# Kernel optimization log

Hardware: AMD Instinct MI355X
Metric: run time of the kernel (lower is better)

## Reference

```python
import math
import jax
import jax.numpy as jnp
from jax import lax


D_MODEL = 2048
BATCH = 2
SEQ = 16384
DEPTH = 2

GRID_W = 64
CTX_LEN = 256
N_EVEN = (DEPTH + 1) // 2
N_ODD = DEPTH // 2
NORM_EPS = 1e-6
DIFF_HEADS = 8
DIFF_QK_DIM = 64
DIFF_V_DIM = 2 * DIFF_QK_DIM
DIFF_SCALE = DIFF_QK_DIM ** -0.5
A_WIDTH = DIFF_HEADS * DIFF_V_DIM
Q_COLS = DIFF_HEADS * 2 * DIFF_QK_DIM
ROPE_THETA = 10000.0
ROPE_AXIS_DIM = DIFF_QK_DIM // 2
Q_BLOCK = 128
SUBLN_EPS = 1e-5
SGU_GROUPS = 8
SGU_CHUNK = 128
SGU_CH = 128
B_WIDTH = SGU_GROUPS * SGU_CH
LN_EPS = 1e-5
EVEN_SPLITS = (Q_COLS, 2 * Q_COLS, 2 * Q_COLS + A_WIDTH, 2 * Q_COLS + A_WIDTH + B_WIDTH)
EVEN_IN = 2 * Q_COLS + A_WIDTH + 2 * B_WIDTH
EVEN_OUT = A_WIDTH + B_WIDTH
HYENA_ORDER = 2
HYENA_WIDTH = D_MODEL
SHORT_CONV = 3
FILTER_EMB = 33
FILTER_BANDS = (FILTER_EMB - 1) // 2
FILTER_HIDDEN = 64
DECAY_TARGET = 1e-2
FAST_DECAY_PCT = 0.3
SLOW_DECAY_PCT = 1.5
MAX_DECAY = math.log(DECAY_TARGET) / FAST_DECAY_PCT
MIN_DECAY = math.log(DECAY_TARGET) / SLOW_DECAY_PCT
D_FF = ((8 * D_MODEL + 3 * 256 - 1) // (3 * 256)) * 256


def rms_norm(x, g, eps=NORM_EPS):
    x32 = x.astype(jnp.float32)
    y = x32 * lax.rsqrt(jnp.mean(x32 * x32, axis=-1, keepdims=True) + eps)
    return (y * g.astype(jnp.float32)).astype(x.dtype)


def layer_norm(x, g, b, eps=LN_EPS):
    x32 = x.astype(jnp.float32)
    mu = jnp.mean(x32, axis=-1, keepdims=True)
    var = jnp.mean(jnp.square(x32 - mu), axis=-1, keepdims=True)
    y = (x32 - mu) * lax.rsqrt(var + eps)
    return (y * g.astype(jnp.float32) + b.astype(jnp.float32)).astype(x.dtype)


def adaln(cond, w, b):
    m = jax.nn.silu(cond) @ w + b
    parts = jnp.split(m, 6, axis=-1)
    if m.ndim == 2:
        parts = [p[:, None, :] for p in parts]
    return parts


def modulate(h, shift, scale):
    return h * (1.0 + scale) + shift


def swiglu(h, w_gate, w_up, w_down):
    return (jax.nn.silu(h @ w_gate) * (h @ w_up)) @ w_down


def axial_rope_tables(n_tokens):
    rows = n_tokens // GRID_W
    row = jnp.repeat(jnp.arange(rows), GRID_W).astype(jnp.float32)
    col = jnp.tile(jnp.arange(GRID_W), rows).astype(jnp.float32)
    inv = 1.0 / (ROPE_THETA ** (jnp.arange(0, ROPE_AXIS_DIM, 2, dtype=jnp.float32) / ROPE_AXIS_DIM))
    ang_r = row[:, None] * inv
    ang_c = col[:, None] * inv
    return (jnp.cos(ang_r), jnp.sin(ang_r), jnp.cos(ang_c), jnp.sin(ang_c))


def _rotate(x, cos, sin):
    x1, x2 = jnp.split(x, 2, axis=-1)
    return jnp.concatenate([x1 * cos - x2 * sin, x2 * cos + x1 * sin], axis=-1)


def apply_axial_rope(x, tables):
    cr, sr, cc, sc = [t[None, :, None, None, :].astype(x.dtype) for t in tables]
    xr, xc = x[..., :ROPE_AXIS_DIM], x[..., ROPE_AXIS_DIM:]
    return jnp.concatenate([_rotate(xr, cr, sr), _rotate(xc, cc, sc)], axis=-1)


def diff_attend(q, k, v, lam):
    s = jnp.einsum('bqhmd,bkhmd->bhmqk', q, k).astype(jnp.float32) * DIFF_SCALE
    p = jax.nn.softmax(s, axis=-1)
    w = (p[:, :, 0] - lam * p[:, :, 1]).astype(v.dtype)
    return jnp.einsum('bhqk,bkhe->bqhe', w, v)


def diff_attention_blocked(q, k, v, lam):
    b, s = q.shape[0], q.shape[1]
    nblk = s // Q_BLOCK
    qb = q.reshape(b, nblk, Q_BLOCK, DIFF_HEADS, 2, DIFF_QK_DIM).swapaxes(0, 1)
    ob = lax.map(lambda qq: diff_attend(qq, k, v, lam), qb)
    return ob.swapaxes(0, 1).reshape(b, s, DIFF_HEADS, DIFF_V_DIM)


def diff_post(o, subln_g, lam_init):
    b, l = o.shape[0], o.shape[1]
    o = rms_norm(o, subln_g, eps=SUBLN_EPS) * (1.0 - lam_init)
    return o.reshape(b, l, A_WIDTH)


def spatial_gating(u, vg, norm_g, norm_b, w_s, b_s):
    b, l = u.shape[0], u.shape[1]
    n = l // SGU_CHUNK
    vv = layer_norm(vg.reshape(b, n, SGU_CHUNK, SGU_GROUPS, SGU_CH), norm_g, norm_b)
    mixed = jnp.einsum('gpq,bnqgc->bnpgc', w_s, vv) + b_s.T[:, :, None]
    return u * mixed.reshape(b, l, B_WIDTH)


def even_mixer(h_ctx, h_lat, w_in, w_out, lam_params, subln_g, sgu_norm_g, sgu_norm_b, sgu_w, sgu_b, layer_idx, need_ctx):
    lam_init = 0.8 - 0.6 * math.exp(-0.3 * layer_idx)
    lp = lam_params.astype(jnp.float32)
    lam = jnp.exp(jnp.sum(lp[0] * lp[1])) - jnp.exp(jnp.sum(lp[2] * lp[3])) + lam_init
    b, s = h_lat.shape[0], h_lat.shape[1]
    n_ctx = h_ctx.shape[1]
    q_l, k_l, v_l, u_l, g_l = jnp.split(h_lat @ w_in, EVEN_SPLITS, axis=-1)
    rope = axial_rope_tables(s)
    q_l = apply_axial_rope(q_l.reshape(b, s, DIFF_HEADS, 2, DIFF_QK_DIM), rope)
    k_l = apply_axial_rope(k_l.reshape(b, s, DIFF_HEADS, 2, DIFF_QK_DIM), rope)
    v_l = v_l.reshape(b, s, DIFF_HEADS, DIFF_V_DIM)
    if need_ctx:
        q_c, k_c, v_c, u_c, g_c = jnp.split(h_ctx @ w_in, EVEN_SPLITS, axis=-1)
    else:
        k_c, v_c = jnp.split(h_ctx @ w_in[:, Q_COLS:2 * Q_COLS + A_WIDTH], [Q_COLS], axis=-1)
    k_c = k_c.reshape(b, n_ctx, DIFF_HEADS, 2, DIFF_QK_DIM)
    v_c = v_c.reshape(b, n_ctx, DIFF_HEADS, DIFF_V_DIM)
    k_all = jnp.concatenate([k_c, k_l], axis=1)
    v_all = jnp.concatenate([v_c, v_l], axis=1)
    a_l = diff_post(diff_attention_blocked(q_l, k_all, v_all, lam), subln_g, lam_init)
    s_l = spatial_gating(jax.nn.gelu(u_l), jax.nn.gelu(g_l), sgu_norm_g, sgu_norm_b, sgu_w, sgu_b)
    y_lat = jnp.concatenate([a_l, s_l], axis=-1) @ w_out
    y_ctx = None
    if need_ctx:
        q_c = q_c.reshape(b, n_ctx, DIFF_HEADS, 2, DIFF_QK_DIM)
        a_c = diff_post(diff_attend(q_c, k_c, v_c, lam), subln_g, lam_init)
        s_c = spatial_gating(jax.nn.gelu(u_c), jax.nn.gelu(g_c), sgu_norm_g, sgu_norm_b, sgu_w, sgu_b)
        y_ctx = jnp.concatenate([a_c, s_c], axis=-1) @ w_out
    return y_ctx, y_lat


def short_conv(z, w, b):
    l = z.shape[1]
    half = SHORT_CONV // 2
    zp = jnp.pad(z, ((0, 0), (half, half), (0, 0)))
    y = b
    for j in range(SHORT_CONV):
        y = y + zp[:, j:j + l] * w[j]
    return y


def hyena_filters(l, w1, b1, w2, b2, w3, b3, freq, w4):
    f32 = jnp.float32
    t = jnp.linspace(0.0, 1.0, l, dtype=f32)[:, None]
    w = 2.0 * math.pi * jnp.arange(l, dtype=f32)[:, None] / l
    f = jnp.linspace(1e-4, FILTER_BANDS - 1, FILTER_BANDS, dtype=f32)[None, :]
    feats = jnp.concatenate([t, jnp.cos(f * w), -jnp.sin(f * w)], axis=-1)
    fr = freq.astype(f32)
    h = jnp.sin(fr[0] * (feats @ w1.astype(f32) + b1.astype(f32)))
    h = jnp.sin(fr[1] * (h @ w2.astype(f32) + b2.astype(f32)))
    h = jnp.sin(fr[2] * (h @ w3.astype(f32) + b3.astype(f32)))
    h = (h @ w4.astype(f32)).reshape(l, HYENA_ORDER, 2, HYENA_WIDTH)
    deltas = jnp.abs(jnp.linspace(MIN_DECAY, MAX_DECAY, HYENA_WIDTH, dtype=f32))
    h = h * jnp.exp(-t * deltas)[:, None, None, :]
    fwd, bwd = h[:, :, 0], h[:, :, 1]
    k2 = jnp.concatenate([fwd, jnp.zeros((1, HYENA_ORDER, HYENA_WIDTH), f32), bwd[1:][::-1]], axis=0)
    k2 = k2 / jnp.sum(jnp.abs(k2), axis=0, keepdims=True)
    return jnp.fft.rfft(k2, axis=0)


def fft_conv(z, kf):
    l = z.shape[1]
    zf = jnp.fft.rfft(z.astype(jnp.float32), n=2 * l, axis=1)
    y = jnp.fft.irfft(zf * kf[None], n=2 * l, axis=1)[:, :l]
    return y.astype(z.dtype)


def hyena_mixer(h, w_in, conv_w, conv_b, fw1, fb1, fw2, fb2, fw3, fb3, ffreq, fw4, fbias, w_out):
    l = h.shape[1]
    v, x1, x2 = jnp.split(short_conv(h @ w_in, conv_w, conv_b), 3, axis=-1)
    kf = hyena_filters(l, fw1, fb1, fw2, fb2, fw3, fb3, ffreq, fw4)
    y = v
    for n, gate in enumerate((x1, x2)):
        y = gate * (fft_conv(y, kf[:, n]) + y * fbias[n])
    return y @ w_out


def setup_inputs(seed: int = 0) -> dict:
    key = jax.random.key(seed)
    ks = iter(jax.random.split(key, 40))
    f32 = jnp.float32

    def nrm(shape, scale):
        return jax.random.normal(next(ks), shape, f32) * scale

    D = D_MODEL
    return {
        'x': nrm((BATCH, SEQ, D), 1.0),
        'c': nrm((BATCH, D), 1.0),
        'ctx': nrm((BATCH, CTX_LEN, D), 1.0),
        'c_ctx': nrm((D,), 1.0),
        'ada_w': nrm((DEPTH, D, 6 * D), 0.5 * D ** -0.5),
        'ada_b': nrm((DEPTH, 6 * D), 0.01),
        'norm1': 1.0 + nrm((DEPTH, D), 0.02),
        'norm2': 1.0 + nrm((DEPTH, D), 0.02),
        'ffn_w_gate': nrm((DEPTH, D, D_FF), D ** -0.5),
        'ffn_w_up': nrm((DEPTH, D, D_FF), D ** -0.5),
        'ffn_w_down': nrm((DEPTH, D_FF, D), D_FF ** -0.5),
        'e_w_in': nrm((N_EVEN, D, EVEN_IN), D ** -0.5),
        'e_w_out': nrm((N_EVEN, EVEN_OUT, D), EVEN_OUT ** -0.5),
        'e_lambda': nrm((N_EVEN, 4, DIFF_QK_DIM), 0.1),
        'e_subln': 1.0 + nrm((N_EVEN, DIFF_V_DIM), 0.02),
        'e_sgu_norm_g': 1.0 + nrm((N_EVEN, SGU_GROUPS, SGU_CH), 0.02),
        'e_sgu_norm_b': nrm((N_EVEN, SGU_GROUPS, SGU_CH), 0.02),
        'e_sgu_w': nrm((N_EVEN, SGU_GROUPS, SGU_CHUNK, SGU_CHUNK), SGU_CHUNK ** -0.5),
        'e_sgu_b': 1.0 + nrm((N_EVEN, SGU_GROUPS, SGU_CHUNK), 0.02),
        'o_w_in': nrm((N_ODD, D, 3 * HYENA_WIDTH), D ** -0.5),
        'o_conv_w': nrm((N_ODD, SHORT_CONV, 3 * HYENA_WIDTH), SHORT_CONV ** -0.5),
        'o_conv_b': nrm((N_ODD, 3 * HYENA_WIDTH), 0.02),
        'o_filt_w1': nrm((N_ODD, FILTER_EMB, FILTER_HIDDEN), FILTER_EMB ** -0.5),
        'o_filt_b1': nrm((N_ODD, FILTER_HIDDEN), 0.02),
        'o_filt_w2': nrm((N_ODD, FILTER_HIDDEN, FILTER_HIDDEN), FILTER_HIDDEN ** -0.5),
        'o_filt_b2': nrm((N_ODD, FILTER_HIDDEN), 0.02),
        'o_filt_w3': nrm((N_ODD, FILTER_HIDDEN, FILTER_HIDDEN), FILTER_HIDDEN ** -0.5),
        'o_filt_b3': nrm((N_ODD, FILTER_HIDDEN), 0.02),
        'o_filt_freq': 1.0 + nrm((N_ODD, 3, FILTER_HIDDEN), 0.02),
        'o_filt_w4': nrm((N_ODD, FILTER_HIDDEN, HYENA_ORDER * 2 * HYENA_WIDTH), FILTER_HIDDEN ** -0.5),
        'o_filt_bias': nrm((N_ODD, HYENA_ORDER, HYENA_WIDTH), 0.5),
        'o_w_out': nrm((N_ODD, HYENA_WIDTH, D), HYENA_WIDTH ** -0.5),
        'final_norm': 1.0 + nrm((D,), 0.02),
# ... rest of the reference not shown
```

## Files before the change

kernel.hip:

```cpp
#include <hip/hip_runtime.h>
#include <hip/hip_cooperative_groups.h>
#include <cstdio>
#include <cstdint>
namespace cg = cooperative_groups;
#ifndef N_LAUNCH_MODE
#define N_LAUNCH_MODE 1
#endif
constexpr int DM = 2048, SEQ = 16384, NB = 2, MLAT = NB * SEQ  , NCTX = 256, MCTX = NB * NCTX  , MALL = MLAT + MCTX  ;
constexpr int DFF = 5632, EVEN_IN = 5120, HY_IN = 6144;
constexpr float MIN_DECAY_F = -3.0701134573253945f, MAX_DECAY_F = -15.350567286626973f;
__device__ __forceinline__ int opaque_tid() { int t = threadIdx.x; asm volatile("" : "+v"(t)); return t; }
namespace pg8 {
#define PG8_LAS __attribute__((address_space(3)))
typedef unsigned short bf16_t;
typedef short bf16x8 __attribute__((ext_vector_type(8)));
typedef float f32x4 __attribute__((ext_vector_type(4)));
typedef unsigned u32x4 __attribute__((ext_vector_type(4)));
constexpr int BM = 256, BK = 64, HALF = 128, HTB = HALF * BK * 2  , STAGE_BYTES = 8 * HTB, NXCD = 8, WGM = 8;

__host__ __device__ __forceinline__ int lds_byte(int r, int c) { const int st = (r >> 4) * 2 + (c >> 5), rr = r & 15, cc = c & 31, ob = rr * 64 + cc * 2; return st * 1024 + (ob ^ (((ob >> 9) & 1) << 5)); }
__host__ __device__ __forceinline__ void stage_rc(int b, int& R, int& C) { const int st = b / 1024, sb = b % 1024, swz = sb ^ (((sb >> 9) & 1) << 5); R = (st >> 1) * 16 + swz / 64; C = (st & 1) * 32 + (swz % 64) / 2; }
__host__ __device__ __forceinline__ int perm32(int rho) { const int n = rho >> 4, i = rho & 15; return 8 * (i >> 2) + 4 * n + (i & 3); }

struct Unit { int pm, pn; };
// ... 327 lines not shown
    asm volatile("s_waitcnt vmcnt(0) lgkmcnt(0)" ::: "memory");
    const int c = lane & 7;
#pragma unroll
    for (int j = 0; j < 4; ++j) { const int n = (lane >> 3) + 8 * j; const LAS float* s = scr + (8 * c) * 33 + n;
        u32x4 o; o.x = pk2(s[0 * 33], s[1 * 33]); o.y = pk2(s[2 * 33], s[3 * 33]); o.z = pk2(s[4 * 33], s[5 * 33]); o.w = pk2(s[6 * 33], s[7 * 33]);
        *(u32x4*)(WT + (size_t)(dst_row0 + n) * K + k0 + 8 * c) = o; }
    asm volatile("s_waitcnt lgkmcnt(0)" ::: "memory");
}
template <int MAP> __device__ __forceinline__ void transpose_matrix(const float* W, int K, int N, bf16* WT, LAS float* scr, int gw, int NGW, int lane) {
    const int nblk = N / 32, nitems = (K / 64) * nblk;
    for (int it = gw; it < nitems; it += NGW) {
        const int kb = it / nblk, nb = it % nblk, n0 = nb * 32; int d = n0;
        if (MAP == 1) d = n0 < 1024 ? n0 + 2048 : (n0 < 3072 ? n0 - 1024 : n0);
        if (MAP == 2) d = 256 * (n0 >> 7) + (n0 & 127);
        if (MAP == 3) d = 256 * (n0 >> 7) + 128 + (n0 & 127);
        transpose_item(W, K, N, WT, d, scr, kb * 64, n0, lane);
    }
}
__device__ __forceinline__ void p0_prologue(const LArgs& a, LAS unsigned char* lds) {
    const int tid = opaque_tid(), lane = tid & 63, wid = tid >> 6;
    const int gw = blockIdx.x * NWAVES + wid, NGW = gridDim.x * NWAVES;
    unsigned char* ws = a.ws;
    LAS float* scr = (LAS float*)(lds + wid * 16384);
    {
        float* mods = (float*)(ws + WS_MODS);
        for (int it = gw; it < 3072; it += NGW) {
            const int layer = it / 1536, r = it % 1536, cc = r >> 3, kc = r & 7, col = cc * 64 + lane;
            const float* w = a.in(I_ADAW) + (size_t)layer * 2048 * 12288 + (size_t)(kc * 256) * 12288 + col;
            const float* c0 = a.in(I_C) + kc * 256; const float* c1 = c0 + 2048; const float* c2 = a.in(I_CCTX) + kc * 256;
            float a0 = 0.f, a1 = 0.f, a2 = 0.f;
#pragma unroll 8
            for (int k = 0; k < 256; ++k) { const float wv = w[(size_t)k * 12288]; a0 += pg8::silu_f(c0[k]) * wv; a1 += pg8::silu_f(c1[k]) * wv; a2 += pg8::silu_f(c2[k]) * wv; }
            if (kc == 0) { const float bb = a.in(I_ADAB)[layer * 12288 + col]; a0 += bb; a1 += bb; a2 += bb; }
            float* m = mods + (size_t)layer * 3 * 12288 + col;
            atomicAdd(m, a0); atomicAdd(m + 12288, a1); atomicAdd(m + 2 * 12288, a2);
        }
    }
    transpose_matrix<1>(a.in(I_EWIN), 2048, EVEN_IN, (bf16*)(ws + WS_WIN), scr, gw, NGW, lane);
    transpose_matrix<0>(a.in(I_EWOUT), 2048, 2048, (bf16*)(ws + WS_WOUT0), scr, gw, NGW, lane);
    transpose_matrix<0>(a.in(I_OWIN), 2048, HY_IN, (bf16*)(ws + WS_OIN), scr, gw, NGW, lane);
    transpose_matrix<0>(a.in(I_OWOUT), 2048, 2048, (bf16*)(ws + WS_OOUT), scr, gw, NGW, lane);
    for (int l = 0; l < 2; ++l) {
        bf16* gu = (bf16*)(ws + (l ? WS_WGU1 : WS_WGU0)); bf16* dn = (bf16*)(ws + (l ? WS_WD1 : WS_WD0));
        transpose_matrix<2>(a.in(I_FG) + (size_t)l * 2048 * DFF, 2048, DFF, gu, scr, gw, NGW, lane);
        transpose_matrix<3>(a.in(I_FU) + (size_t)l * 2048 * DFF, 2048, DFF, gu, scr, gw, NGW, lane);
        transpose_matrix<0>(a.in(I_FD) + (size_t)l * 2048 * DFF, DFF, 2048, dn, scr, gw, NGW, lane);
    }
    {
        bf16* W4X = (bf16*)(ws + WS_W4X); const float* w4 = a.in(I_FW4);
        for (int e = blockIdx.x * NTHR + tid; e < 64 * 8192; e += gridDim.x * NTHR) {
            const int k = e >> 13, col = e & 8191; const float w = w4[e]; const unsigned hi = f2bf(w); const unsigned lo = f2bf(w - bf2f(hi));
            bf16* o = W4X + (size_t)col * 256 + k; o[0] = (bf16)hi; o[64] = (bf16)hi; o[128] = (bf16)lo; o[192] = (bf16)lo;
        }
    }
    {
        bf16* H3X = (bf16*)(ws + WS_H3X);
        const float* w1 = a.in(I_FW1); const float* w2 = a.in(I_FW2); const float* w3 = a.in(I_FW3);
        const float b1 = a.in(I_FB1)[lane], b2 = a.in(I_FB2)[lane], b3 = a.in(I_FB3)[lane];
        const float fr0 = a.in(I_FFREQ)[lane] * 0.15915494309189535f, fr1 = a.in(I_FFREQ)[64 + lane] * 0.15915494309189535f, fr2 = a.in(I_FFREQ)[128 + lane] * 0.15915494309189535f;
        float w1c[33], w2c[64], w3c[64];
#pragma unroll
        for (int f = 0; f < 33; ++f) w1c[f] = w1[f * 64 + lane];
#pragma unroll
        for (int k = 0; k < 64; ++k) { w2c[k] = w2[k * 64 + lane]; w3c[k] = w3[k * 64 + lane]; }
        for (int pos = gw; pos < SEQ; pos += NGW) {
            float feat = 0.f;
            { const int bidx = (lane >= 17) ? lane - 17 : lane - 1; const float fb = 1e-4f + (float)(bidx < 0 ? 0 : bidx) * ((15.f - 1e-4f) / 15.f);
              double rv = (double)fb * (double)pos * (1.0 / 16384.0); rv -= __builtin_floor(rv); const float rf = (float)rv;
              if (lane == 0) feat = (float)pos * (1.f / 16383.f); else if (lane <= 16) feat = __builtin_amdgcn_cosf(rf); else if (lane <= 32) feat = -__builtin_amdgcn_sinf(rf); }
            float acc = b1;
#pragma unroll
            for (int f = 0; f < 33; ++f) acc += __builtin_bit_cast(float, __builtin_amdgcn_readlane(__builtin_bit_cast(int, feat), f)) * w1c[f];
            float h = __builtin_amdgcn_sinf(__builtin_amdgcn_fractf(fr0 * acc));
            acc = b2;
#pragma unroll
            for (int k = 0; k < 64; ++k) acc += __builtin_bit_cast(float, __builtin_amdgcn_readlane(__builtin_bit_cast(int, h), k)) * w2c[k];
            h = __builtin_amdgcn_sinf(__builtin_amdgcn_fractf(fr1 * acc));
            acc = b3;
#pragma unroll
            for (int k = 0; k < 64; ++k) acc += __builtin_bit_cast(float, __builtin_amdgcn_readlane(__builtin_bit_cast(int, h), k)) * w3c[k];
            h = __builtin_amdgcn_sinf(__builtin_amdgcn_fractf(fr2 * acc));
            const unsigned hi = f2bf(h), lo = f2bf(h - bf2f(hi));
            bf16* o = H3X + (size_t)pos * 256 + lane; o[0] = (bf16)hi; o[64] = (bf16)lo; o[128] = (bf16)hi; o[192] = (bf16)lo;
        }
    }
}

template <int SRC> __device__ __forceinline__ void prenorm_rows(const LArgs& a, int nrows, const float* nw, const float* mods_layer, int shift_part, bf16* dst) {
    const int tid = opaque_tid(), lane = tid & 63, wid = tid >> 6, gw = blockIdx.x * NWAVES + wid, NGW = gridDim.x * NWAVES;
    for (int chunk = gw; chunk < nrows / 16; chunk += NGW) {
        const int row0 = chunk * 16; const float* src0; int cond;
        if (SRC == 0) { if (row0 < MCTX) { src0 = a.in(I_CTX) + (size_t)row0 * DM; cond = 2; } else { src0 = a.in(I_X) + (size_t)(row0 - MCTX) * DM; cond = (row0 - MCTX) >> 14; } }
        else { src0 = (const float*)(a.ws + WS_X) + (size_t)row0 * DM; cond = row0 >> 14; }
        const float* sh = mods_layer + (size_t)cond * 12288 + shift_part * 2048; const float* sc = sh + 2048;
        f32x4 cs[8], sv[8];
#pragma unroll
        for (int j = 0; j < 8; ++j) { const int col = 4 * lane + 256 * j; cs[j] = *(const f32x4*)(nw + col) * (*(const f32x4*)(sc + col) + 1.f); sv[j] = *(const f32x4*)(sh + col); }
#pragma unroll 2
        for (int r = 0; r < 16; ++r) {
            const float* src = src0 + (size_t)r * DM; f32x4 v[8]; float ss = 0.f;
#pragma unroll
            for (int j = 0; j < 8; ++j) { v[j] = *(const f32x4*)(src + 4 * lane + 256 * j); ss += (v[j].x * v[j].x + v[j].y * v[j].y) + (v[j].z * v[j].z + v[j].w * v[j].w); }
            const float rn = 1.f / sqrtf(wave_sum(ss) * (1.f / DM) + 1e-6f);
#pragma unroll
            for (int j = 0; j < 8; ++j) { const int col = 4 * lane + 256 * j; const f32x4 o = v[j] * rn * cs[j] + sv[j]; u32x2 pq; pq.x = pk2(o.x, o.y); pq.y = pk2(o.z, o.w); *(u32x2*)(dst + (size_t)(row0 + r) * DM + col) = pq; }
        }
    }
}
__device__ __forceinline__ void final_norm_rows(const LArgs& a) {
    const int tid = opaque_tid(), lane = tid & 63, wid = tid >> 6, gw = blockIdx.x * NWAVES + wid, NGW = gridDim.x * NWAVES;
    const float* nw = a.in(I_FNORM);
    f32x4 cs[8];
#pragma unroll
    for (int j = 0; j < 8; ++j) cs[j] = *(const f32x4*)(nw + 4 * lane + 256 * j);
    for (int chunk = gw; chunk < MLAT / 16; chunk += NGW) {
#pragma unroll 2
        for (int r = 0; r < 16; ++r) {
            const int row = chunk * 16 + r; const float* src = (const float*)(a.ws + WS_X) + (size_t)row * DM; f32x4 v[8]; float ss = 0.f;
#pragma unroll
            for (int j = 0; j < 8; ++j) { v[j] = *(const f32x4*)(src + 4 * lane + 256 * j); ss += (v[j].x * v[j].x + v[j].y * v[j].y) + (v[j].z * v[j].z + v[j].w * v[j].w); }
            const float rn = 1.f / sqrtf(wave_sum(ss) * (1.f / DM) + 1e-6f);
#pragma unroll
            for (int j = 0; j < 8; ++j) { const int col = 4 * lane + 256 * j; *(f32x4*)(a.out + (size_t)row * DM + col) = v[j] * rn * cs[j]; }
        }
    }
}

__device__ __forceinline__ void attn_phase(const LArgs& a, LAS unsigned char* lds) {
    const int tid = opaque_tid(), lane = tid & 63, wid = tid >> 6, pr = wid >> 1, mp = wid & 1, r32 = lane & 31, hi = lane >> 5;
    const bf16* Qg = (const bf16*)(a.ws + WS_Q); const bf16* Kg = (const bf16*)(a.ws + WS_K); const bf16* Vt = (const bf16*)(a.ws + WS_VT);
    bf16* act = (bf16*)(a.ws + WS_H);
    float lam;
    { const float* lp = a.in(I_ELAM); const float v = wave_sum(lp[lane] * lp[64 + lane]), w = wave_sum(lp[128 + lane] * lp[192 + lane]); lam = __expf(v) - __expf(w) + 0.2f; }
    constexpr int KROW = 272, VROW = 144, KBUF = 64 * KROW, VBUF = 128 * VROW, NT = 260;
    const int xaddr = (lane ^ 32) << 2;
    const int kappa = (r32 & 16) | ((r32 & 4) << 1) | ((r32 & 8) >> 1) | (r32 & 3);
    const int krow_t = tid >> 4, kch = tid & 15, vrow_t = tid >> 3, vch = tid & 7;
    const float* subln = a.in(I_ESUBLN);
    for (int u = blockIdx.x; u < 2048; u += gridDim.x) {
        const int bh = u >> 7, qb = u & 127, b = bh >> 3, h = bh & 7;
        const bf16* Qp = Qg + (size_t)(b * SEQ + qb * 128 + pr * 32 + r32) * 1024 + h * 128 + mp * 64 + hi * 8;
        bf16x8 qf[4];
#pragma unroll
        for (int ks = 0; ks < 4; ++ks) qf[ks] = *(const bf16x8*)(Qp + ks * 16);
        f32x16 o[4];
#pragma unroll
        for (int d = 0; d < 4; ++d)
#pragma unroll
            for (int r = 0; r < 16; ++r) o[d][r] = 0.f;
        float mrun = -1e30f, lrun = 0.f;
        const bf16* kgp = Kg + (size_t)krow_t * 1024 + h * 128 + kch * 8;
        const bf16* vgp = Vt + (size_t)(h * 128 + vrow_t) * MALL + vch * 8;
        u32x4 kreg[2], vreg[2];
#define ATT_LOAD(K0, K1, V0, V1, j) do { const int kb0_ = (j) < 4 ? b * NCTX + (j) * 64 : MCTX + b * SEQ + ((j) - 4) * 64; \
            K0 = *(const u32x4*)(kgp + (size_t)kb0_ * 1024); K1 = *(const u32x4*)(kgp + (size_t)(kb0_ + 32) * 1024); \
            V0 = *(const u32x4*)(vgp + kb0_); V1 = *(const u32x4*)(vgp + (size_t)64 * MALL + kb0_); } while (0)
#define ATT_STORE(K0, K1, V0, V1, kbuf, vbuf) do { LAS unsigned char* kb_ = lds + (kbuf) * KBUF; LAS unsigned char* vb_ = lds + 2 * KBUF + (vbuf) * VBUF; \
            *(LAS u32x4*)(kb_ + krow_t * KROW + kch * 16) = K0; *(LAS u32x4*)(kb_ + (krow_t + 32) * KROW + kch * 16) = K1; \
            *(LAS u32x4*)(vb_ + vrow_t * VROW + vch * 16) = V0; *(LAS u32x4*)(vb_ + (vrow_t + 64) * VROW + vch * 16) = V1; } while (0)
#define ATT_PV(vbuf) do { const LAS unsigned char* vb_ = lds + 2 * KBUF + (vbuf) * VBUF; \
            _Pragma("unroll") for (int kstep = 0; kstep < 4; ++kstep) { const bf16x8 pf = __builtin_bit_cast(bf16x8, pw[kstep]); \
                _Pragma("unroll") for (int d = 0; d < 4; ++d) { const bf16x8 vf = *(const LAS bf16x8*)(vb_ + (32 * d + r32) * VROW + kstep * 32 + hi * 16); \
                    o[d] = __builtin_amdgcn_mfma_f32_32x32x16_bf16(vf, pf, o[d], 0, 0, 0); } } } while (0)
#define ATT_BAR() asm volatile("s_waitcnt lgkmcnt(0)\n\ts_barrier" ::: "memory")
        const bool late = wid >= 4;
        u32x4 pw[4];
#pragma unroll
        for (int i = 0; i < 4; ++i) pw[i] = (u32x4){0u, 0u, 0u, 0u};
        u32x4 ka0, ka1, va0, va1, kb0, kb1, vb0, vb1;
        ATT_LOAD(ka0, ka1, va0, va1, 0); ATT_STORE(ka0, ka1, va0, va1, 0, 0); ATT_LOAD(ka0, ka1, va0, va1, 1); __syncthreads();
        int vprev = 2, vcur = 0, vnext = 1;
#define ATT_TILE(j, SK0, SK1, SV0, SV1, LK0, LK1, LV0, LV1) do { \
            const int cur = (j) & 1; \
            if ((j) + 2 < NT) ATT_LOAD(LK0, LK1, LV0, LV1, (j) + 2); \
            if (late && (j) > 0) ATT_PV(vprev); \
            const LAS unsigned char* kb_ = lds + cur * KBUF; \
            f32x16 s[2]; \
            _Pragma("unroll") for (int kb = 0; kb < 2; ++kb) { \
                _Pragma("unroll") for (int r = 0; r < 16; ++r) s[kb][r] = 0.f; \
                _Pragma("unroll") for (int ks = 0; ks < 4; ++ks) { const bf16x8 kf = *(const LAS bf16x8*)(kb_ + (32 * kb + kappa) * KROW + mp * 128 + ks * 32 + hi * 16); \
                    s[kb] = __builtin_amdgcn_mfma_f32_32x32x16_bf16(kf, qf[ks], s[kb], 0, 0, 0); } } \
            float mx = s[0][0]; \
            _Pragma("unroll") for (int r = 1; r < 16; ++r) mx = fmaxf(mx, s[0][r]); \
            _Pragma("unroll") for (int r = 0; r < 16; ++r) mx = fmaxf(mx, s[1][r]); \
            mx = fmaxf(mx, xor32_get(mx, xaddr)); \
            const float mnew = fmaxf(mrun, mx); \
            if (__any(mnew > mrun)) { \
                const float alpha = __builtin_amdgcn_exp2f(mrun - mnew); lrun *= alpha; \
                _Pragma("unroll") for (int d = 0; d < 4; ++d) _Pragma("unroll") for (int r = 0; r < 16; ++r) o[d][r] *= alpha; \
                mrun = mnew; } \
            float psum = 0.f; \
            _Pragma("unroll") for (int kb = 0; kb < 2; ++kb) _Pragma("unroll") for (int r = 0; r < 16; ++r) { const float pv = __builtin_amdgcn_exp2f(s[kb][r] - mrun); s[kb][r] = pv; psum += pv; } \
            lrun += psum; \
            _Pragma("unroll") for (int kb = 0; kb < 2; ++kb) _Pragma("unroll") for (int g = 0; g < 2; ++g) { \
                    u32x4 w4; w4.x = pg8::cvt_pk_bf16(s[kb][8 * g + 0], s[kb][8 * g + 1]); w4.y = pg8::cvt_pk_bf16(s[kb][8 * g + 2], s[kb][8 * g + 3]); \
                    w4.z = pg8::cvt_pk_bf16(s[kb][8 * g + 4], s[kb][8 * g + 5]); w4.w = pg8::cvt_pk_bf16(s[kb][8 * g + 6], s[kb][8 * g + 7]); \
                    pw[2 * kb + g] = w4; } \
            if (!late) ATT_PV(vcur); \
            if ((j) + 1 < NT) ATT_STORE(SK0, SK1, SV0, SV1, cur ^ 1, vnext); \
            ATT_BAR(); \
            { const int t_ = vprev; vprev = vcur; vcur = vnext; vnext = t_; } } while (0)
        for (int j = 0; j < NT; j += 2) {
            ATT_TILE(j, ka0, ka1, va0, va1, kb0, kb1, vb0, vb1);
            ATT_TILE(j + 1, kb0, kb1, vb0, vb1, ka0, ka1, va0, va1);
        }
#undef ATT_TILE
#undef ATT_BAR
        if (late) ATT_PV(vprev);
        __syncthreads();
#undef ATT_LOAD
#undef ATT_STORE
#undef ATT_PV
        const float ltot = lrun + xor32_get(lrun, xaddr); const float inv = 1.f / ltot;
        LAS float* xch = (LAS float*)lds + pr * 4096;
        if (mp == 1) { const float f = inv * lam;
#pragma unroll
            for (int d = 0; d < 4; ++d)
#pragma unroll
                for (int r = 0; r < 16; ++r) xch[(d * 16 + r) * 64 + lane] = o[d][r] * f; }
        __syncthreads();
        if (mp == 0) {
            float ss = 0.f;
#pragma unroll
            for (int d = 0; d < 4; ++d)
#pragma unroll
                for (int r = 0; r < 16; ++r) { const float dv = o[d][r] * inv - xch[(d * 16 + r) * 64 + lane]; o[d][r] = dv; ss += dv * dv; }
            ss += xor32_get(ss, xaddr);
            const float rn = (1.f / sqrtf(ss * (1.f / 128.f) + 1e-5f)) * 0.8f;
            bf16* orow = act + (size_t)(b * SEQ + qb * 128 + pr * 32 + r32) * DM + h * 128;
#pragma unroll
            for (int d = 0; d < 4; ++d)
#pragma unroll
                for (int j4 = 0; j4 < 4; ++j4) { const int dv0 = 32 * d + 8 * j4 + 4 * hi; const f32x4 g = *(const f32x4*)(subln + dv0);
                    u32x2 w; w.x = pk2(o[d][4 * j4 + 0] * rn * g.x, o[d][4 * j4 + 1] * rn * g.y); w.y = pk2(o[d][4 * j4 + 2] * rn * g.z, o[d][4 * j4 + 3] * rn * g.w);
                    *(u32x2*)(orow + dv0) = w; }
        }
        __syncthreads();
    }
}

__device__ __forceinline__ void sgu_phase(const LArgs& a, LAS unsigned char* lds) {
    const int tid = opaque_tid(), lane = tid & 63, wid = tid >> 6;
    LAS float* Ws = (LAS float*)lds; LAS float* VV = Ws + 128 * 128;
    const bf16* Ug = (const bf16*)(a.ws + WS_U); const bf16* Gg = (const bf16*)(a.ws + WS_G); bf16* act = (bf16*)(a.ws + WS_H);
    for (int u = blockIdx.x; u < 2048; u += gridDim.x) {
        const int g = u & 7, row0 = (u >> 3) * 128;
        const f32x4* wsrc = (const f32x4*)(a.in(I_ESW) + (size_t)g * 16384);
#pragma unroll
        for (int i = 0; i < 8; ++i) ((LAS f32x4*)Ws)[tid + NTHR * i] = wsrc[tid + NTHR * i];
        const float ng0 = a.in(I_ESNG)[g * 128 + 2 * lane], ng1 = a.in(I_ESNG)[g * 128 + 2 * lane + 1], nb0 = a.in(I_ESNB)[g * 128 + 2 * lane], nb1 = a.in(I_ESNB)[g * 128 + 2 * lane + 1];
#pragma unroll
        for (int rr = 0; rr < 16; ++rr) {
            const int r = wid * 16 + rr; const unsigned pk = *(const unsigned*)(Gg + (size_t)(row0 + r) * 1024 + g * 128 + 2 * lane);
            const float x0 = bf2f(pk & 0xffffu), x1 = bf2f(pk >> 16);
            const float mean = wave_sum(x0 + x1) * (1.f / 128.f); const float d0 = x0 - mean, d1 = x1 - mean;
            const float rstd = 1.f / sqrtf(wave_sum(d0 * d0 + d1 * d1) * (1.f / 128.f) + 1e-5f);
            *(LAS f32x2*)(VV + r * 128 + 2 * lane) = (f32x2){d0 * rstd * ng0 + nb0, d1 * rstd * ng1 + nb1};
        }
        __syncthreads();
        const int c0 = 4 * (tid & 31), p0 = 8 * (tid >> 5);
        f32x4 acc[8];
#pragma unroll
        for (int i = 0; i < 8; ++i) acc[i] = (f32x4){0.f, 0.f, 0.f, 0.f};
        for (int q = 0; q < 128; q += 4) {
            f32x4 v[4];
#pragma unroll
            for (int qq = 0; qq < 4; ++qq) v[qq] = *(const LAS f32x4*)(VV + (q + qq) * 128 + c0);
#pragma unroll
            for (int i = 0; i < 8; ++i) { const f32x4 w = *(const LAS f32x4*)(Ws + (p0 + i) * 128 + q); acc[i] += v[0] * w.x + v[1] * w.y + v[2] * w.z + v[3] * w.w; }
        }
#pragma unroll
        for (int i = 0; i < 8; ++i) {
            const int p = p0 + i; const float bs = a.in(I_ESB)[g * 128 + p];
            const u32x2 uu = *(const u32x2*)(Ug + (size_t)(row0 + p) * 1024 + g * 128 + c0);
            const f32x4 o = (f32x4){bf2f(uu.x & 0xffffu), bf2f(uu.x >> 16), bf2f(uu.y & 0xffffu), bf2f(uu.y >> 16)} * (acc[i] + bs);
            u32x2 w; w.x = pk2(o.x, o.y); w.y = pk2(o.z, o.w);
            *(u32x2*)(act + (size_t)(row0 + p) * DM + 1024 + g * 128 + c0) = w;
        }
        __syncthreads();
    }
}

__device__ __forceinline__ void bfly_fwd(f32x2& x0, f32x2& x1, f32x2& x2, f32x2& x3, const f32x2 w1) {
    const f32x2 w2 = cmul(w1, w1);
    const f32x2 y0 = x0 + x2, y1 = x1 + x3, y2 = cmul(x0 - x2, w1), t = cmul(x1 - x3, w1); const f32x2 y3 = {t.y, -t.x};
    x0 = y0 + y1; x1 = cmul(y0 - y1, w2); x2 = y2 + y3; x3 = cmul(y2 - y3, w2);
}
__device__ __forceinline__ void bfly_inv(f32x2& x0, f32x2& x1, f32x2& x2, f32x2& x3, const f32x2 w2) {
    const f32x2 w = cmul(w2, w2);
    const f32x2 t1 = cmul(x1, w), t3 = cmul(x3, w);
    const f32x2 y0 = x0 + t1, y1 = x0 - t1, y2 = x2 + t3, y3 = x2 - t3;
    const f32x2 u2 = cmul(y2, w2), u3 = cmul(y3, w2); const f32x2 u3i = {-u3.y, u3.x};
    x0 = y0 + u2; x1 = y1 + u3i; x2 = y0 - u2; x3 = y1 - u3i;
}
__device__ __forceinline__ void fft_fwd(LAS f32x2* X, int tid) {
    const f32x2 R1 = {0.92387953251128674f, -0.38268343236508977f}, R2 = {0.70710678118654752f, -0.70710678118654752f}, R3 = {0.38268343236508977f, -0.92387953251128674f};
    for (int lgb = 10; lgb >= 2; lgb -= 4) {
        const int h = 1 << lgb; const float inv16h = 1.f / (float)(16 * h);
#pragma unroll 2
        for (int G = tid; G < 1024; G += NTHR) {
            const int j = G & (h - 1), base = ((G >> lgb) << (lgb + 4)) + j;
            f32x2 x[4][4];
#pragma unroll
            for (int a = 0; a < 4; ++a)
#pragma unroll
                for (int bb = 0; bb < 4; ++bb) x[a][bb] = X[base + a * 4 * h + bb * h];
            const float rev = (float)j * inv16h; const f32x2 wb = {__builtin_amdgcn_cosf(rev), -__builtin_amdgcn_sinf(rev)};
            bfly_fwd(x[0][0], x[1][0], x[2][0], x[3][0], wb);
            bfly_fwd(x[0][1], x[1][1], x[2][1], x[3][1], cmul(wb, R1));
            bfly_fwd(x[0][2], x[1][2], x[2][2], x[3][2], cmul(wb, R2));
            bfly_fwd(x[0][3], x[1][3], x[2][3], x[3][3], cmul(wb, R3));
            const f32x2 wb2 = cmul(wb, wb), wl = cmul(wb2, wb2);
#pragma unroll
            for (int a = 0; a < 4; ++a) bfly_fwd(x[a][0], x[a][1], x[a][2], x[a][3], wl);
#pragma unroll
            for (int a = 0; a < 4; ++a)
#pragma unroll
                for (int bb = 0; bb < 4; ++bb) X[base + a * 4 * h + bb * h] = x[a][bb];
        }
        __syncthreads();
    }
#pragma unroll 4
    for (int q = tid; q < 4096; q += NTHR) {
        const int i0 = 4 * q; f32x2 x0 = X[i0], x1 = X[i0 + 1], x2 = X[i0 + 2], x3 = X[i0 + 3];
        bfly_fwd(x0, x1, x2, x3, (f32x2){1.f, 0.f});
        X[i0] = x0; X[i0 + 1] = x1; X[i0 + 2] = x2; X[i0 + 3] = x3;
    }
    __syncthreads();
}
__device__ __forceinline__ void fft_inv(LAS f32x2* X, int tid) {
    const f32x2 R1 = {0.92387953251128674f, 0.38268343236508977f}, R2 = {0.70710678118654752f, 0.70710678118654752f}, R3 = {0.38268343236508977f, 0.92387953251128674f};
    for (int lga = 0; lga <= 8; lga += 4) {
        const int h = 1 << lga; const float inv16h = 1.f / (float)(16 * h);
#pragma unroll 2
        for (int G = tid; G < 1024; G += NTHR) {
            const int j = G & (h - 1), base = ((G >> lga) << (lga + 4)) + j;
            f32x2 x[4][4];
#pragma unroll
            for (int a = 0; a < 4; ++a)
#pragma unroll
                for (int bb = 0; bb < 4; ++bb) x[a][bb] = X[base + a * 4 * h + bb * h];
            const float rev = (float)j * inv16h; const f32x2 wb = {__builtin_amdgcn_cosf(rev), __builtin_amdgcn_sinf(rev)};
            const f32x2 wb2 = cmul(wb, wb), wl = cmul(wb2, wb2);
#pragma unroll
            for (int a = 0; a < 4; ++a) bfly_inv(x[a][0], x[a][1], x[a][2], x[a][3], wl);
            bfly_inv(x[0][0], x[1][0], x[2][0], x[3][0], wb);
            bfly_inv(x[0][1], x[1][1], x[2][1], x[3][1], cmul(wb, R1));
            bfly_inv(x[0][2], x[1][2], x[2][2], x[3][2], cmul(wb, R2));
            bfly_inv(x[0][3], x[1][3], x[2][3], x[3][3], cmul(wb, R3));
#pragma unroll
            for (int a = 0; a < 4; ++a)
#pragma unroll
                for (int bb = 0; bb < 4; ++bb) X[base + a * 4 * h + bb * h] = x[a][bb];
        }
        __syncthreads();
    }
#pragma unroll 4
    for (int q = tid; q < 4096; q += NTHR) {
        f32x2 x0 = X[q], x1 = X[q + 4096], x2 = X[q + 8192], x3 = X[q + 12288];
        const float rev = (float)q * (1.f / 16384.f);
        bfly_inv(x0, x1, x2, x3, (f32x2){__builtin_amdgcn_cosf(rev), __builtin_amdgcn_sinf(rev)});
        X[q] = x0; X[q + 4096] = x1; X[q + 8192] = x2; X[q + 12288] = x3;
    }
    __syncthreads();
}
// ... 347 lines not shown
```

Baseline: 12.84 ms.

## Software-pipeline V LDS reads against PV MFMAs in attention loop

Restructures the attention PV step so that V fragments are read from LDS in double-buffered register sets (vfa/vfb) interleaved with MFMAs, using sched_barrier to enforce the ordering. For early waves, the first V fragment read is issued before the softmax. The global K/V prefetch distance is reduced from two tiles to one, which drops the second register set, and the custom waitcnt barrier is replaced with __syncthreads. The aim is to hide LDS latency behind MFMA work. In exchange there is less global-load lookahead and higher register pressure from the eight bf16x8 V buffers.

```diff
diff --git a/kernel.hip b/kernel.hip
--- a/kernel.hip
+++ b/kernel.hip
@@ -503,65 +503,84 @@
         const bf16* kgp = Kg + (size_t)krow_t * 1024 + h * 128 + kch * 8;
         const bf16* vgp = Vt + (size_t)(h * 128 + vrow_t) * MALL + vch * 8;
         u32x4 kreg[2], vreg[2];
-#define ATT_LOAD(K0, K1, V0, V1, j) do { const int kb0_ = (j) < 4 ? b * NCTX + (j) * 64 : MCTX + b * SEQ + ((j) - 4) * 64; \
-            K0 = *(const u32x4*)(kgp + (size_t)kb0_ * 1024); K1 = *(const u32x4*)(kgp + (size_t)(kb0_ + 32) * 1024); \
-            V0 = *(const u32x4*)(vgp + kb0_); V1 = *(const u32x4*)(vgp + (size_t)64 * MALL + kb0_); } while (0)
-#define ATT_STORE(K0, K1, V0, V1, kbuf, vbuf) do { LAS unsigned char* kb_ = lds + (kbuf) * KBUF; LAS unsigned char* vb_ = lds + 2 * KBUF + (vbuf) * VBUF; \
-            *(LAS u32x4*)(kb_ + krow_t * KROW + kch * 16) = K0; *(LAS u32x4*)(kb_ + (krow_t + 32) * KROW + kch * 16) = K1; \
-            *(LAS u32x4*)(vb_ + vrow_t * VROW + vch * 16) = V0; *(LAS u32x4*)(vb_ + (vrow_t + 64) * VROW + vch * 16) = V1; } while (0)
-#define ATT_PV(vbuf) do { const LAS unsigned char* vb_ = lds + 2 * KBUF + (vbuf) * VBUF; \
-            _Pragma("unroll") for (int kstep = 0; kstep < 4; ++kstep) { const bf16x8 pf = __builtin_bit_cast(bf16x8, pw[kstep]); \
-                _Pragma("unroll") for (int d = 0; d < 4; ++d) { const bf16x8 vf = *(const LAS bf16x8*)(vb_ + (32 * d + r32) * VROW + kstep * 32 + hi * 16); \
-                    o[d] = __builtin_amdgcn_mfma_f32_32x32x16_bf16(vf, pf, o[d], 0, 0, 0); } } } while (0)
-#define ATT_BAR() asm volatile("s_waitcnt lgkmcnt(0)\n\ts_barrier" ::: "memory")
+#define ATT_LOAD(j) do { const int kb0_ = (j) < 4 ? b * NCTX + (j) * 64 : MCTX + b * SEQ + ((j) - 4) * 64; \
+            kreg[0] = *(const u32x4*)(kgp + (size_t)kb0_ * 1024); kreg[1] = *(const u32x4*)(kgp + (size_t)(kb0_ + 32) * 1024); \
+            vreg[0] = *(const u32x4*)(vgp + kb0_); vreg[1] = *(const u32x4*)(vgp + (size_t)64 * MALL + kb0_); } while (0)
+#define ATT_STORE(kbuf, vbuf) do { LAS unsigned char* kb_ = lds + (kbuf) * KBUF; LAS unsigned char* vb_ = lds + 2 * KBUF + (vbuf) * VBUF; \
+            *(LAS u32x4*)(kb_ + krow_t * KROW + kch * 16) = kreg[0]; *(LAS u32x4*)(kb_ + (krow_t + 32) * KROW + kch * 16) = kreg[1]; \
+            *(LAS u32x4*)(vb_ + vrow_t * VROW + vch * 16) = vreg[0]; *(LAS u32x4*)(vb_ + (vrow_t + 64) * VROW + vch * 16) = vreg[1]; } while (0)
+#define ATT_VRD(DST, vb_, kstep) do { _Pragma("unroll") for (int d = 0; d < 4; ++d) DST[d] = *(const LAS bf16x8*)((vb_) + (32 * d + r32) * VROW + (kstep) * 32 + hi * 16); } while (0)
+#define ATT_VMM(SRC, kstep) do { const bf16x8 pf = __builtin_bit_cast(bf16x8, pw[kstep]); _Pragma("unroll") for (int d = 0; d < 4; ++d) o[d] = __builtin_amdgcn_mfma_f32_32x32x16_bf16(SRC[d], pf, o[d], 0, 0, 0); } while (0)
+#define ATT_PV_PRE(vbuf) do { const LAS unsigned char* vb_ = lds + 2 * KBUF + (vbuf) * VBUF; ATT_VRD(vfa, vb_, 0); __builtin_amdgcn_sched_barrier(0); } while (0)
+#define ATT_PV(vbuf, PRE) do { const LAS unsigned char* vb_ = lds + 2 * KBUF + (vbuf) * VBUF; \
+            if (!(PRE)) ATT_VRD(vfa, vb_, 0); \
+            ATT_VRD(vfb, vb_, 1); __builtin_amdgcn_sched_barrier(0); ATT_VMM(vfa, 0); __builtin_amdgcn_sched_barrier(0); \
+            ATT_VRD(vfa, vb_, 2); __builtin_amdgcn_sched_barrier(0); ATT_VMM(vfb, 1); __builtin_amdgcn_sched_barrier(0); \
+            ATT_VRD(vfb, vb_, 3); __builtin_amdgcn_sched_barrier(0); ATT_VMM(vfa, 2); __builtin_amdgcn_sched_barrier(0); \
+            ATT_VMM(vfb, 3); } while (0)
         const bool late = wid >= 4;
-        u32x4 pw[4];
+        u32x4 pw[4]; bf16x8 vfa[4], vfb[4];
 #pragma unroll
         for (int i = 0; i < 4; ++i) pw[i] = (u32x4){0u, 0u, 0u, 0u};
-        u32x4 ka0, ka1, va0, va1, kb0, kb1, vb0, vb1;
-        ATT_LOAD(ka0, ka1, va0, va1, 0); ATT_STORE(ka0, ka1, va0, va1, 0, 0); ATT_LOAD(ka0, ka1, va0, va1, 1); __syncthreads();
+        ATT_LOAD(0); ATT_STORE(0, 0); __syncthreads();
         int vprev = 2, vcur = 0, vnext = 1;
-#define ATT_TILE(j, SK0, SK1, SV0, SV1, LK0, LK1, LV0, LV1) do { \
-            const int cur = (j) & 1; \
-            if ((j) + 2 < NT) ATT_LOAD(LK0, LK1, LV0, LV1, (j) + 2); \
-            if (late && (j) > 0) ATT_PV(vprev); \
-            const LAS unsigned char* kb_ = lds + cur * KBUF; \
-            f32x16 s[2]; \
-            _Pragma("unroll") for (int kb = 0; kb < 2; ++kb) { \
-                _Pragma("unroll") for (int r = 0; r < 16; ++r) s[kb][r] = 0.f; \
-                _Pragma("unroll") for (int ks = 0; ks < 4; ++ks) { const bf16x8 kf = *(const LAS bf16x8*)(kb_ + (32 * kb + kappa) * KROW + mp * 128 + ks * 32 + hi * 16); \
-                    s[kb] = __builtin_amdgcn_mfma_f32_32x32x16_bf16(kf, qf[ks], s[kb], 0, 0, 0); } } \
-            float mx = s[0][0]; \
-            _Pragma("unroll") for (int r = 1; r < 16; ++r) mx = fmaxf(mx, s[0][r]); \
-            _Pragma("unroll") for (int r = 0; r < 16; ++r) mx = fmaxf(mx, s[1][r]); \
-            mx = fmaxf(mx, xor32_get(mx, xaddr)); \
-            const float mnew = fmaxf(mrun, mx); \
-            if (__any(mnew > mrun)) { \
-                const float alpha = __builtin_amdgcn_exp2f(mrun - mnew); lrun *= alpha; \
-                _Pragma("unroll") for (int d = 0; d < 4; ++d) _Pragma("unroll") for (int r = 0; r < 16; ++r) o[d][r] *= alpha; \
-                mrun = mnew; } \
-            float psum = 0.f; \
-            _Pragma("unroll") for (int kb = 0; kb < 2; ++kb) _Pragma("unroll") for (int r = 0; r < 16; ++r) { const float pv = __builtin_amdgcn_exp2f(s[kb][r] - mrun); s[kb][r] = pv; psum += pv; } \
-            lrun += psum; \
-            _Pragma("unroll") for (int kb = 0; kb < 2; ++kb) _Pragma("unroll") for (int g = 0; g < 2; ++g) { \
-                    u32x4 w4; w4.x = pg8::cvt_pk_bf16(s[kb][8 * g + 0], s[kb][8 * g + 1]); w4.y = pg8::cvt_pk_bf16(s[kb][8 * g + 2], s[kb][8 * g + 3]); \
-                    w4.z = pg8::cvt_pk_bf16(s[kb][8 * g + 4], s[kb][8 * g + 5]); w4.w = pg8::cvt_pk_bf16(s[kb][8 * g + 6], s[kb][8 * g + 7]); \
-                    pw[2 * kb + g] = w4; } \
-            if (!late) ATT_PV(vcur); \
-            if ((j) + 1 < NT) ATT_STORE(SK0, SK1, SV0, SV1, cur ^ 1, vnext); \
-            ATT_BAR(); \
-            { const int t_ = vprev; vprev = vcur; vcur = vnext; vnext = t_; } } while (0)
-        for (int j = 0; j < NT; j += 2) {
-            ATT_TILE(j, ka0, ka1, va0, va1, kb0, kb1, vb0, vb1);
-            ATT_TILE(j + 1, kb0, kb1, vb0, vb1, ka0, ka1, va0, va1);
-        }
-#undef ATT_TILE
-#undef ATT_BAR
-        if (late) ATT_PV(vprev);
+        for (int j = 0; j < NT; ++j) {
+            const int cur = j & 1;
+            if (j + 1 < NT) ATT_LOAD(j + 1);
+            if (late && j > 0) ATT_PV(vprev, 0);
+            const LAS unsigned char* kb_ = lds + cur * KBUF;
+            f32x16 s[2];
+#pragma unroll
+            for (int kb = 0; kb < 2; ++kb) {
+#pragma unroll
+                for (int r = 0; r < 16; ++r) s[kb][r] = 0.f;
+#pragma unroll
+                for (int ks = 0; ks < 4; ++ks) { const bf16x8 kf = *(const LAS bf16x8*)(kb_ + (32 * kb + kappa) * KROW + mp * 128 + ks * 32 + hi * 16);
+                    s[kb] = __builtin_amdgcn_mfma_f32_32x32x16_bf16(kf, qf[ks], s[kb], 0, 0, 0); }
+            }
+            if (!late) ATT_PV_PRE(vcur);
+            float mx = s[0][0];
+#pragma unroll
+            for (int r = 1; r < 16; ++r) mx = fmaxf(mx, s[0][r]);
+#pragma unroll
+            for (int r = 0; r < 16; ++r) mx = fmaxf(mx, s[1][r]);
+            mx = fmaxf(mx, xor32_get(mx, xaddr));
+            const float mnew = fmaxf(mrun, mx);
+            if (__any(mnew > mrun)) {
+                const float alpha = __builtin_amdgcn_exp2f(mrun - mnew); lrun *= alpha;
+#pragma unroll
+                for (int d = 0; d < 4; ++d)
+#pragma unroll
+                    for (int r = 0; r < 16; ++r) o[d][r] *= alpha;
+                mrun = mnew;
+            }
+            float psum = 0.f;
+#pragma unroll
+            for (int kb = 0; kb < 2; ++kb)
+#pragma unroll
+                for (int r = 0; r < 16; ++r) { const float pv = __builtin_amdgcn_exp2f(s[kb][r] - mrun); s[kb][r] = pv; psum += pv; }
+            lrun += psum;
+#pragma unroll
+            for (int kb = 0; kb < 2; ++kb)
+#pragma unroll
+                for (int g = 0; g < 2; ++g) {
+                    u32x4 w4; w4.x = pg8::cvt_pk_bf16(s[kb][8 * g + 0], s[kb][8 * g + 1]); w4.y = pg8::cvt_pk_bf16(s[kb][8 * g + 2], s[kb][8 * g + 3]);
+                    w4.z = pg8::cvt_pk_bf16(s[kb][8 * g + 4], s[kb][8 * g + 5]); w4.w = pg8::cvt_pk_bf16(s[kb][8 * g + 6], s[kb][8 * g + 7]);
+                    pw[2 * kb + g] = w4;
+                }
+            if (!late) ATT_PV(vcur, 1);
+            if (j + 1 < NT) ATT_STORE(cur ^ 1, vnext);
+            __syncthreads();
+            { const int t_ = vprev; vprev = vcur; vcur = vnext; vnext = t_; }
+        }
+        if (late) ATT_PV(vprev, 0);
         __syncthreads();
 #undef ATT_LOAD
 #undef ATT_STORE
 #undef ATT_PV
+#undef ATT_PV_PRE
+#undef ATT_VRD
+#undef ATT_VMM
         const float ltot = lrun + xor32_get(lrun, xaddr); const float inv = 1.f / ltot;
         LAS float* xch = (LAS float*)lds + pr * 4096;
         if (mp == 1) { const float f = inv * lam;
```

Measured after the change: 12.83 ms. No clear change (-0.1%).
